# Kernel optimization log

Measured on AMD Instinct MI355X. Metric: run time of the kernel, lower is better.

The kernel has to match this reference:

```python
"""Two-layer interleaved hybrid trunk for a chunk-causal streaming encoder.

Layer i uses token mixer (i mod 2): 0 -> differential attention (Diff-Transformer),
1 -> DSA sparse attention (lightning indexer + top-k gathered keys). Every layer is
pre-RMSNorm token mixer + residual, then pre-RMSNorm squared-ReLU MLP + residual.
All softmax mixers use QK-norm and partial rotary (first quarter of each head dim,
theta=500000). Mixing is chunk-causal with chunks of 64 frames.

Inputs:  x (BATCH, SEQ, D_MODEL) float32, positions (BATCH, SEQ) int32, parameters
         stacked per mixer type (leading dim = number of layers using that mixer).
Output:  (BATCH, SEQ, D_MODEL)
"""
import math
import jax, jax.numpy as jnp
from jax import lax

D_MODEL = 1024
BATCH = 2
SEQ = 8192
DEPTH = 2

CHUNK = 64
Q_BLOCK = 128
ROPE_THETA = 500000.0
ROPE_FRACTION = 4
NORM_EPS = 1e-6
N_MIXERS = 2
DIFF_HEAD_DIM = 64
DIFF_HEADS = D_MODEL // (2 * DIFF_HEAD_DIM)
DIFF_V_DIM = 2 * DIFF_HEAD_DIM
DSA_HEAD_DIM = 64
DSA_HEADS = D_MODEL // DSA_HEAD_DIM
DSA_Q_RANK = D_MODEL // 4
IDX_HEADS = 8
IDX_DIM = 64
TOPK_MAX = 256
D_FF = 4 * D_MODEL

N_DIFF_LAYERS = (DEPTH + 1) // 2
N_DSA_LAYERS = DEPTH // 2


def rms_norm(x, g=None):
    xf = x.astype(jnp.float32)
    y = xf * lax.rsqrt(jnp.mean(xf * xf, axis=-1, keepdims=True) + NORM_EPS)
    if g is not None:
        y = y * g.astype(jnp.float32)
    return y.astype(x.dtype)


def rope_tables(positions, head_dim):
    rot = head_dim // ROPE_FRACTION
    inv = ROPE_THETA ** (-jnp.arange(0, rot, 2, dtype=jnp.float32) / rot)
    ang = positions.astype(jnp.float32)[..., None] * inv
    return jnp.cos(ang)[:, :, None, :], jnp.sin(ang)[:, :, None, :]


def apply_partial_rope(x, cos, sin):
    half = cos.shape[-1]
    rot = 2 * half
    x1 = x[..., :half].astype(jnp.float32)
    x2 = x[..., half:rot].astype(jnp.float32)
    r = jnp.concatenate([x1 * cos - x2 * sin, x2 * cos + x1 * sin], axis=-1).astype(x.dtype)
    return jnp.concatenate([r, x[..., rot:]], axis=-1)


def diff_attention(h, w_in, q_g, k_g, lam_q1, lam_k1, lam_q2, lam_k2, subln_g, w_out,
                   cos, sin, lam_init):
    B, S, _ = h.shape
    H, d = DIFF_HEADS, DIFF_HEAD_DIM
    proj = h @ w_in
    q, k, v = jnp.split(proj, [2 * H * d, 4 * H * d], axis=-1)
    q = apply_partial_rope(rms_norm(q.reshape(B, S, 2 * H, d), q_g), cos, sin) * (d ** -0.5)
    k = apply_partial_rope(rms_norm(k.reshape(B, S, 2 * H, d), k_g), cos, sin)
    q = q.reshape(B, S, H, 2, d)
    k = k.reshape(B, S, H, 2, d)
    v = v.reshape(B, S, H, DIFF_V_DIM)
    lam = (jnp.exp(jnp.sum(lam_q1.astype(jnp.float32) * lam_k1.astype(jnp.float32)))
           - jnp.exp(jnp.sum(lam_q2.astype(jnp.float32) * lam_k2.astype(jnp.float32)))
           + lam_init)
    n_blocks = S // Q_BLOCK
    key_chunk = jnp.arange(S) // CHUNK
    q_blocks = q.reshape(B, n_blocks, Q_BLOCK, H, 2, d).swapaxes(0, 1)

    def block(args):
        qb, start = args
        q_chunk = (start + jnp.arange(Q_BLOCK)) // CHUNK
        mask = key_chunk[None, :] <= q_chunk[:, None]
        s = jnp.einsum('bqhcd,bkhcd->bhcqk', qb, k).astype(jnp.float32)
        p = jax.nn.softmax(jnp.where(mask, s, -jnp.inf), axis=-1)
        a = p[:, :, 0] - lam * p[:, :, 1]
        return jnp.einsum('bhqk,bkhe->bqhe', a.astype(v.dtype), v)

    o = lax.map(block, (q_blocks, jnp.arange(n_blocks) * Q_BLOCK))
    o = o.swapaxes(0, 1).reshape(B, S, H, DIFF_V_DIM)
    o = rms_norm(o, subln_g) * (1.0 - lam_init)
    return o.reshape(B, S, H * DIFF_V_DIM) @ w_out


def dsa_attention(h, w_in, cq_g, w_uq, w_uq_idx, q_g, k_g, w_out, cos, sin):
    B, S, _ = h.shape
    H, d, R, HI, DI = DSA_HEADS, DSA_HEAD_DIM, DSA_Q_RANK, IDX_HEADS, IDX_DIM
    proj = h @ w_in
    c_q, k, v, k_idx, w_idx = jnp.split(
        proj, [R, R + H * d, R + 2 * H * d, R + 2 * H * d + DI], axis=-1)
    c_q = rms_norm(c_q, cq_g)
    q = (c_q @ w_uq).reshape(B, S, H, d)
    q_idx = apply_partial_rope((c_q @ w_uq_idx).reshape(B, S, HI, DI), cos, sin)
    k_idx = apply_partial_rope(rms_norm(k_idx)[:, :, None, :], cos, sin)[:, :, 0]
    w_idx = w_idx * ((HI ** -0.5) * (DI ** -0.5))
    q = apply_partial_rope(rms_norm(q, q_g), cos, sin) * (d ** -0.5)
    k = apply_partial_rope(rms_norm(k.reshape(B, S, H, d), k_g), cos, sin)
    v = v.reshape(B, S, H, d)
    topk = min(TOPK_MAX, S // 4)
    n_blocks = S // Q_BLOCK
    key_chunk = jnp.arange(S) // CHUNK
    qb_all = q.reshape(B, n_blocks, Q_BLOCK, H, d).swapaxes(0, 1)
    qib_all = q_idx.reshape(B, n_blocks, Q_BLOCK, HI, DI).swapaxes(0, 1)
    wb_all = w_idx.reshape(B, n_blocks, Q_BLOCK, HI).swapaxes(0, 1)
    gather = jax.vmap(lambda arr, ids: arr[ids])

    def block(args):
        qb, qib, wb, start = args
        q_chunk = (start + jnp.arange(Q_BLOCK)) // CHUNK
        mask = key_chunk[None, :] <= q_chunk[:, None]
        dots = jnp.einsum('bqhe,bke->bqhk', qib, k_idx).astype(jnp.float32)
        score = jnp.einsum('bqh,bqhk->bqk', wb.astype(jnp.float32), jax.nn.relu(dots))
        score = jnp.where(mask, score, -jnp.inf)
        vals, idx = lax.top_k(score, topk)
        valid = jnp.isfinite(vals)
        kg = gather(k, idx)
        vg = gather(v, idx)
        s = jnp.einsum('bqhd,bqkhd->bhqk', qb, kg).astype(jnp.float32)
        p = jax.nn.softmax(jnp.where(valid[:, None], s, -jnp.inf), axis=-1)
        return jnp.einsum('bhqk,bqkhd->bqhd', p.astype(vg.dtype), vg)

    o = lax.map(block, (qb_all, qib_all, wb_all, jnp.arange(n_blocks) * Q_BLOCK))
    o = o.swapaxes(0, 1).reshape(B, S, H * d)
    return o @ w_out


def sq_relu_mlp(h, w1, w2):
    u = jax.nn.relu(h @ w1)
    return (u * u) @ w2


def setup_inputs(seed: int = 0) -> dict:
    key = jax.random.key(seed)
    ks = iter(jax.random.split(key, 32))
    D = D_MODEL

    def nrm(shape, scale):
        return jax.random.normal(next(ks), shape, jnp.float32) * scale

    def gain(shape):
        return 1.0 + nrm(shape, 0.02)

    nA, nB = N_DIFF_LAYERS, N_DSA_LAYERS
    dsa_in = DSA_Q_RANK + 2 * DSA_HEADS * DSA_HEAD_DIM + IDX_DIM + IDX_HEADS
    x = nrm((BATCH, SEQ, D), 1.0)
    offset = jax.random.randint(next(ks), (BATCH, 1), 0, 4096, dtype=jnp.int32)
    positions = (offset + jnp.arange(SEQ, dtype=jnp.int32)[None, :]).astype(jnp.int32)
    return {
        "x": x,
        "positions": positions,
        "norm_mix": gain((DEPTH, D)),
        "norm_mlp": gain((DEPTH, D)),
        "mlp_w1": nrm((DEPTH, D, D_FF), D ** -0.5),
        "mlp_w2": nrm((DEPTH, D_FF, D), D_FF ** -0.5),
        "diff_w_in": nrm((nA, D, 6 * DIFF_HEADS * DIFF_HEAD_DIM), D ** -0.5),
        "diff_q_norm": gain((nA, DIFF_HEAD_DIM)),
        "diff_k_norm": gain((nA, DIFF_HEAD_DIM)),
        "diff_lam_q1": nrm((nA, DIFF_HEAD_DIM), 0.1),
        "diff_lam_k1": nrm((nA, DIFF_HEAD_DIM), 0.1),
        "diff_lam_q2": nrm((nA, DIFF_HEAD_DIM), 0.1),
        "diff_lam_k2": nrm((nA, DIFF_HEAD_DIM), 0.1),
        "diff_subln": gain((nA, DIFF_V_DIM)),
        "diff_w_out": nrm((nA, DIFF_HEADS * DIFF_V_DIM, D), (DIFF_HEADS * DIFF_V_DIM) ** -0.5),
        "dsa_w_in": nrm((nB, D, dsa_in), D ** -0.5),
        "dsa_cq_norm": gain((nB, DSA_Q_RANK)),
        "dsa_w_uq": nrm((nB, DSA_Q_RANK, DSA_HEADS * DSA_HEAD_DIM), DSA_Q_RANK ** -0.5),
        "dsa_w_uq_idx": nrm((nB, DSA_Q_RANK, IDX_HEADS * IDX_DIM), DSA_Q_RANK ** -0.5),
        "dsa_q_norm": gain((nB, DSA_HEAD_DIM)),
        "dsa_k_norm": gain((nB, DSA_HEAD_DIM)),
        "dsa_w_out": nrm((nB, DSA_HEADS * DSA_HEAD_DIM, D), (DSA_HEADS * DSA_HEAD_DIM) ** -0.5),
    }


def reference(x, positions, norm_mix, norm_mlp, mlp_w1, mlp_w2,
              diff_w_in, diff_q_norm, diff_k_norm, diff_lam_q1, diff_lam_k1,
              diff_lam_q2, diff_lam_k2, diff_subln, diff_w_out,
              dsa_w_in, dsa_cq_norm, dsa_w_uq, dsa_w_uq_idx, dsa_q_norm, dsa_k_norm,
              dsa_w_out):
    cos, sin = rope_tables(positions, DIFF_HEAD_DIM)
    for i in range(DEPTH):
        h = rms_norm(x, norm_mix[i])
        j = i // N_MIXERS
        if i % N_MIXERS == 0:
            lam_init = 0.8 - 0.6 * math.exp(-0.3 * i)
            mix = diff_attention(h, diff_w_in[j], diff_q_norm[j], diff_k_norm[j],
                                 diff_lam_q1[j], diff_lam_k1[j], diff_lam_q2[j],
                                 diff_lam_k2[j], diff_subln[j], diff_w_out[j],
                                 cos, sin, lam_init)
        else:
            mix = dsa_attention(h, dsa_w_in[j], dsa_cq_norm[j], dsa_w_uq[j],
                                dsa_w_uq_idx[j], dsa_q_norm[j], dsa_k_norm[j],
                                dsa_w_out[j], cos, sin)
        x = x + mix
        x = x + sq_relu_mlp(rms_norm(x, norm_mlp[i]), mlp_w1[i], mlp_w2[i])
    return x
```

## Files before the change

### kernel.hip

```cpp
#include <hip/hip_runtime.h>
#include <stdint.h>
#include <math.h>
#include <stdio.h>
#ifndef PROBE_PHASE
#define PROBE_PHASE (-1)
#endif
#define LAS __attribute__((address_space(3)))
#define GAS __attribute__((address_space(1)))
typedef unsigned short bf16_t;
typedef short bf16x8 __attribute__((ext_vector_type(8)));
typedef float f32x4 __attribute__((ext_vector_type(4)));
typedef float f32x16 __attribute__((ext_vector_type(16)));
typedef unsigned u32x4 __attribute__((ext_vector_type(4)));
typedef unsigned u32x2 __attribute__((ext_vector_type(2)));

constexpr int BATCH = 2, SEQ = 8192, DM = 1024, DFF = 4096, TOK = BATCH * SEQ;
constexpr float EPS = 1e-6f;
constexpr float LOG2E = 1.4426950408889634f;
constexpr int NIN1 = 2376, NIN1P = 2560;
constexpr size_t MiB = 1u << 20;
constexpr size_t WS_XB = 0, WS_Q = 32 * MiB, WS_K = 64 * MiB, WS_V = 96 * MiB, WS_U = 32 * MiB;
constexpr size_t WS_CQ = 160 * MiB, WS_QI = 168 * MiB, WS_KI = 184 * MiB, WS_MASK = 186 * MiB;
constexpr size_t WS_CS = 204 * MiB, WS_MISC = 205 * MiB, WS_PART = 206 * MiB, WS_CQP = 207 * MiB, WS_WIDX = 207 * MiB + 256 * 1024;
constexpr size_t WS_QIN = WS_MISC + 512 * 1024;
// ... 140 lines not shown
#pragma unroll
            for (int b = 0; b < 2; ++b)
#pragma unroll
                for (int m = 0; m < 4; ++m)
#pragma unroll
                    for (int n = 0; n < 2; ++n) acc[a][b][m][n] = (f32x4){0.f, 0.f, 0.f, 0.f};
        cur = nxt; cA = nA; cB = nB; ++ui;
        if constexpr (ALIGN_EPI) { if (wr == 1) PG8_BAR; }
    }
    PG8_WAIT_V(0);
    if constexpr (!ALIGN_EPI) { if (wr == 0) PG8_BAR; }
    PG8_BAR;
    if constexpr (Epi::AFTER_DRAIN) { E.fused(acc, cur, wr, wc, fr, fq, lds, wid, lane); S.done(cur); }
#undef PG8_SA
#undef PG8_SB
#undef PG8_STAGE
#undef PG8_LDA
#undef PG8_LDB
#undef PG8_MMA
#undef PG8_WAIT_V
#undef PG8_WAIT_L
#undef PG8_BAR
#undef PG8_SCHED
}
}
typedef f32x4 acc_t[2][2][4][2];

__device__ __forceinline__ float rstd_from_parts16(const float* __restrict__ part, int row) {
    const f32x4* p = (const f32x4*)(part + (size_t)row * 16);
    const f32x4 a = p[0], b = p[1], c = p[2], d = p[3];
    const float s = ((a[0] + a[1]) + (a[2] + a[3])) + ((b[0] + b[1]) + (b[2] + b[3])) + ((c[0] + c[1]) + (c[2] + c[3])) + ((d[0] + d[1]) + (d[2] + d[3]));
    return 1.0f / sqrtf(s * (1.0f / 1024.0f) + EPS);
}
__device__ __forceinline__ float quad_sum(float s) { s += __shfl_xor(s, 16); s += __shfl_xor(s, 32); return s; }
__device__ __forceinline__ float sumsq16(const f32x4 (&v)[2][2]) {
    float s = 0.f;
#pragma unroll
    for (int bj = 0; bj < 2; ++bj)
#pragma unroll
        for (int n = 0; n < 2; ++n) s += (v[bj][n][0] * v[bj][n][0] + v[bj][n][1] * v[bj][n][1]) + (v[bj][n][2] * v[bj][n][2] + v[bj][n][3] * v[bj][n][3]);
    return s;
}
__device__ __forceinline__ void head_norm_rope(f32x4 (&v)[2][2], bool do_norm, bool use_gain, const f32x4 (&g)[2][2], const float* __restrict__ cs_row, int fq, float scale) {
    if (do_norm) {
        const float ss = quad_sum(sumsq16(v));
        const float rn = 1.0f / sqrtf(ss * (1.0f / 64.0f) + EPS);
#pragma unroll
        for (int bj = 0; bj < 2; ++bj)
#pragma unroll
            for (int n = 0; n < 2; ++n) { v[bj][n] = v[bj][n] * rn; if (use_gain) v[bj][n] = v[bj][n] * g[bj][n]; }
    }
    if (fq == 0) {
        const f32x4* c4 = (const f32x4*)cs_row;
#pragma unroll
        for (int n = 0; n < 2; ++n) {
            const f32x4 c = c4[n], s = c4[2 + n];
            const f32x4 x1 = v[0][n], x2 = v[1][n];
            v[0][n] = x1 * c - x2 * s;
            v[1][n] = x2 * c + x1 * s;
        }
    }
    if (scale != 1.0f) {
#pragma unroll
        for (int bj = 0; bj < 2; ++bj)
#pragma unroll
            for (int n = 0; n < 2; ++n) v[bj][n] = v[bj][n] * scale;
    }
}
__device__ __forceinline__ void store_bf16x16(bf16_t* p, const f32x4 (&v)[2][2]) {
#pragma unroll
    for (int bj = 0; bj < 2; ++bj) {
        u32x4 w; w.x = cvt_pk_bf16(v[bj][0][0], v[bj][0][1]); w.y = cvt_pk_bf16(v[bj][0][2], v[bj][0][3]); w.z = cvt_pk_bf16(v[bj][1][0], v[bj][1][1]); w.w = cvt_pk_bf16(v[bj][1][2], v[bj][1][3]);
        *(u32x4*)(p + 8 * bj) = w;
    }
}
__device__ __forceinline__ void load_gain16(f32x4 (&g)[2][2], const float* __restrict__ gp, int fq) {
#pragma unroll
    for (int bj = 0; bj < 2; ++bj)
#pragma unroll
        for (int n = 0; n < 2; ++n) g[bj][n] = *(const f32x4*)(gp + 16 * fq + 8 * bj + 4 * n);
}

struct EpiQKV0 {
    static constexpr bool PERM = false, AFTER_DRAIN = false;
    const float* part; const float* cs; const float* qg; const float* kg; bf16_t* QKV; size_t stride; float qscale;
    __device__ __forceinline__ void operator()(const acc_t& acc, const pg8::Unit& u, int wr, int wc, int fr, int fq) const {
        const int kind = u.pn >> 2, head = (u.pn & 3) * 4 + wc;
        bf16_t* dst = QKV + (size_t)kind * stride + head * 64 + 16 * fq;
        f32x4 g[2][2] = {};
        if (kind < 2) load_gain16(g, kind == 0 ? qg : kg, fq);
#pragma unroll
        for (int ai = 0; ai < 2; ++ai)
#pragma unroll
            for (int m = 0; m < 4; ++m) {
                const int row = u.pm * 256 + ai * 128 + wr * 64 + m * 16 + fr;
                const float rs = rstd_from_parts16(part, row);
                f32x4 v[2][2];
#pragma unroll
                for (int bj = 0; bj < 2; ++bj)
#pragma unroll
                    for (int n = 0; n < 2; ++n) v[bj][n] = acc[ai][bj][m][n] * rs;
                if (kind < 2) head_norm_rope(v, true, true, g, cs + (size_t)row * 16, fq, kind == 0 ? qscale : 1.0f);
                store_bf16x16(dst + (size_t)row * DM, v);
            }
    }
};
struct EpiResid {
    static constexpr bool PERM = false, AFTER_DRAIN = false;
    const float* R; float* out; bf16_t* xb; float* part;
    __device__ __forceinline__ void operator()(const acc_t& acc, const pg8::Unit& u, int wr, int wc, int fr, int fq) const {
        const int col0 = u.pn * 256 + wc * 64 + 16 * fq;
#pragma unroll
        for (int ai = 0; ai < 2; ++ai)
#pragma unroll
            for (int m = 0; m < 4; ++m) {
                const int row = u.pm * 256 + ai * 128 + wr * 64 + m * 16 + fr;
                const size_t off = (size_t)row * DM + col0;
                f32x4 v[2][2];
#pragma unroll
                for (int bj = 0; bj < 2; ++bj)
#pragma unroll
                    for (int n = 0; n < 2; ++n) v[bj][n] = *(const f32x4*)(R + off + 8 * bj + 4 * n) + acc[ai][bj][m][n];
#pragma unroll
                for (int bj = 0; bj < 2; ++bj)
#pragma unroll
                    for (int n = 0; n < 2; ++n) *(f32x4*)(out + off + 8 * bj + 4 * n) = v[bj][n];
                if (xb) store_bf16x16(xb + off, v);
                if (part) { const float ss = quad_sum(sumsq16(v)); if (fq == 0) part[(size_t)row * 16 + u.pn * 4 + wc] = ss; }
            }
    }
};
struct EpiUp {
    static constexpr bool PERM = false, AFTER_DRAIN = false;
    const float* part; bf16_t* U;
    __device__ __forceinline__ void operator()(const acc_t& acc, const pg8::Unit& u, int wr, int wc, int fr, int fq) const {
        const int col0 = u.pn * 256 + wc * 64 + 16 * fq;
#pragma unroll
        for (int ai = 0; ai < 2; ++ai)
#pragma unroll
            for (int m = 0; m < 4; ++m) {
                const int row = u.pm * 256 + ai * 128 + wr * 64 + m * 16 + fr;
                const float rs = rstd_from_parts16(part, row);
                f32x4 v[2][2];
#pragma unroll
                for (int bj = 0; bj < 2; ++bj)
#pragma unroll
                    for (int n = 0; n < 2; ++n) {
                        f32x4 t = acc[ai][bj][m][n] * rs;
#pragma unroll
                        for (int j = 0; j < 4; ++j) { const float r = fmaxf(t[j], 0.f); t[j] = r * r; }
                        v[bj][n] = t;
                    }
                store_bf16x16(U + (size_t)row * DFF + col0, v);
            }
    }
};
struct EpiIn1 {
    static constexpr bool PERM = false, AFTER_DRAIN = false;
    const float* part; const float* cs; const float* kg; bf16_t* CQ; float* cqp; bf16_t* K; bf16_t* V; bf16_t* KI; float* widx; float wscale;
    __device__ __forceinline__ void operator()(const acc_t& acc, const pg8::Unit& u, int wr, int wc, int fr, int fq) const {
        const int pn = u.pn;
        if (pn == 9 && wc >= 2) return;
        f32x4 g[2][2] = {};
        if (pn >= 1 && pn <= 4) load_gain16(g, kg, fq);
#pragma unroll
        for (int ai = 0; ai < 2; ++ai)
#pragma unroll
            for (int m = 0; m < 4; ++m) {
                const int row = u.pm * 256 + ai * 128 + wr * 64 + m * 16 + fr;
                const float rs = rstd_from_parts16(part, row);
                f32x4 v[2][2];
#pragma unroll
                for (int bj = 0; bj < 2; ++bj)
#pragma unroll
                    for (int n = 0; n < 2; ++n) v[bj][n] = acc[ai][bj][m][n] * rs;
                if (pn == 0) {
                    store_bf16x16(CQ + (size_t)row * 256 + wc * 64 + 16 * fq, v);
                    const float ss = quad_sum(sumsq16(v)); if (fq == 0) cqp[(size_t)row * 4 + wc] = ss;
                } else if (pn <= 4) {
                    head_norm_rope(v, true, true, g, cs + (size_t)row * 16, fq, 1.0f);
                    store_bf16x16(K + (size_t)row * DM + ((pn - 1) * 4 + wc) * 64 + 16 * fq, v);
                } else if (pn <= 8) {
                    store_bf16x16(V + (size_t)row * DM + ((pn - 5) * 4 + wc) * 64 + 16 * fq, v);
                } else if (wc == 0) {
                    head_norm_rope(v, true, false, g, cs + (size_t)row * 16, fq, 1.0f);
                    store_bf16x16(KI + (size_t)row * 64 + 16 * fq, v);
                } else if (fq == 0) {
                    *(f32x4*)(widx + (size_t)row * 8) = v[0][0] * wscale; *(f32x4*)(widx + (size_t)row * 8 + 4) = v[0][1] * wscale;
                }
            }
    }
};
struct EpiQup {
    static constexpr bool PERM = false, AFTER_DRAIN = false;
    const float* cqp; const float* cs; const float* qg; const float* widx; bf16_t* Q; bf16_t* QI; float* qin; float qscale;
    __device__ __forceinline__ void operator()(const acc_t& acc, const pg8::Unit& u, int wr, int wc, int fr, int fq) const {
        const int pn = u.pn;
        f32x4 g[2][2] = {};
        if (pn < 4) load_gain16(g, qg, fq);
#pragma unroll
        for (int ai = 0; ai < 2; ++ai)
#pragma unroll
            for (int m = 0; m < 4; ++m) {
                const int row = u.pm * 256 + ai * 128 + wr * 64 + m * 16 + fr;
                const f32x4 cp = *(const f32x4*)(cqp + (size_t)row * 4);
                const float rs = 1.0f / sqrtf(((cp[0] + cp[1]) + (cp[2] + cp[3])) * (1.0f / 256.0f) + EPS);
                f32x4 v[2][2];
#pragma unroll
                for (int bj = 0; bj < 2; ++bj)
#pragma unroll
                    for (int n = 0; n < 2; ++n) v[bj][n] = acc[ai][bj][m][n] * rs;
                if (pn < 4) {
                    head_norm_rope(v, true, true, g, cs + (size_t)row * 16, fq, qscale);
                    store_bf16x16(Q + (size_t)row * DM + (pn * 4 + wc) * 64 + 16 * fq, v);
                } else {
                    const int hh = (pn - 4) * 4 + wc;
                    head_norm_rope(v, false, false, g, cs + (size_t)row * 16, fq, 1.0f);
                    const float nrm = sqrtf(quad_sum(sumsq16(v)));
                    const float inv = nrm > 0.f ? 1.0f / (8.2f * nrm) : 0.f;
#pragma unroll
                    for (int bj = 0; bj < 2; ++bj)
#pragma unroll
                        for (int n = 0; n < 2; ++n) v[bj][n] = v[bj][n] * inv;
                    store_bf16x16(QI + (size_t)row * 512 + hh * 64 + 16 * fq, v);
                    if (fq == 0) qin[(size_t)row * 8 + hh] = widx[(size_t)row * 8 + hh] * (8.2f * nrm);
                }
            }
    }
};
typedef GAS unsigned gu32;
#define RLX_AGENT __ATOMIC_RELAXED, __HIP_MEMORY_SCOPE_AGENT
#define LDS_WAIT() asm volatile("s_waitcnt lgkmcnt(0)" ::: "memory")
#define VM_WAIT() asm volatile("s_waitcnt vmcnt(0)" ::: "memory")

constexpr int RING_BYTES = 143360;
constexpr int MISC_OFF = RING_BYTES + 320;
constexpr int LDS_BYTES = 147456;
constexpr int NWAVES = 8;

// ... 182 lines not shown
}

constexpr int A0_STAGE = 32768;
template <int VAR = 0> __device__ __forceinline__ void attn0_unit(LAS unsigned char* lds, const int wave, int b, int h, int qb, const bf16_t* Q, const bf16_t* __restrict__ K, const bf16_t* __restrict__ V, bf16_t* O,
                                           float lam, const float* __restrict__ subg, float outscale, bool dry) {
    const int lane = fresh_lane(), r32 = lane & 31, hi = lane >> 5;
    const int cc = wave >> 2, rb = wave & 3;
    const size_t rowbase = (size_t)b * SEQ;
    const int q0 = qb * 128 + rb * 32;
    const int NT = 2 * qb + 2;
    const int mylast = 2 * qb + (rb >> 1);
    const int krow = 8 * wave + (lane >> 3), kch = att_k_src_chunk(krow, lane & 7);
    const bf16_t* ksrc0 = K + (rowbase + krow) * DM + (2 * h + 0) * 64 + kch * 8;
    const bf16_t* ksrc1 = K + (rowbase + krow) * DM + (2 * h + 1) * 64 + kch * 8;
    const int vp0 = wave, vp1 = wave + 8;
    const int vrow0 = 4 * vp0 + (lane >> 4), vrow1 = 4 * vp1 + (lane >> 4), vs = lane & 15;
    const bf16_t* vsrc0 = V + (rowbase + vrow0) * DM + h * 128 + ((((vs >> 2) ^ (vrow0 & 3)) << 2) | (vs & 3)) * 8;
    const bf16_t* vsrc1 = V + (rowbase + vrow1) * DM + h * 128 + ((((vs >> 2) ^ (vrow1 & 3)) << 2) | (vs & 3)) * 8;
    const unsigned ldsb = (unsigned)(unsigned long long)lds;
#define A0_ISSUE(t, st) do { const unsigned sb_ = (unsigned)__builtin_amdgcn_readfirstlane(ldsb + (st) * A0_STAGE); const size_t go_ = (size_t)(t) * 64 * DM; \
        glds16(ksrc0 + go_, sb_ + wave * 1024); glds16(ksrc1 + go_, sb_ + 8192 + wave * 1024); \
        glds16(vsrc0 + go_, sb_ + 16384 + vp0 * 1024); glds16(vsrc1 + go_, sb_ + 16384 + vp1 * 1024); } while (0)
    bf16x8 qr[4];
    { const bf16_t* Qw = Q + (rowbase + q0) * DM + (2 * h + cc) * 64;
#pragma unroll
      for (int d0 = 0; d0 < 4; ++d0) qr[d0] = *(const bf16x8*)(Qw + (size_t)r32 * DM + d0 * 16 + hi * 8); }
    A0_ISSUE(0, 0); A0_ISSUE(1, 1);
    f32x16 o[4]; o[0] = (f32x16){}; o[1] = (f32x16){}; o[2] = (f32x16){}; o[3] = (f32x16){};
    float l = 0.f;
    int koff[4], vboff[4];
    { const int sw = (r32 >> 1) & 7, q4 = (lane & 15) >> 2, vbase = (4 * hi + q4) * 256 + ((lane >> 4) & 1) * 32 + (lane & 3) * 8;
#pragma unroll
      for (int d = 0; d < 4; ++d) { koff[d] = r32 * 128 + (((2 * d + hi) ^ sw) << 4); vboff[d] = vbase + ((d ^ q4) << 6); } }
    bf16x8 pa[4]; pa[0] = (bf16x8){}; pa[1] = (bf16x8){}; pa[2] = (bf16x8){}; pa[3] = (bf16x8){};
    int sk = 0, sv = 3;
    for (int t = 0; t <= NT; ++t) {
        if (t + 1 < NT) ATT_WAIT_BAR_N(4); else ATT_WAIT_BAR();
        if (t + 2 < NT) A0_ISSUE(t + 2, ((sk + 2) & 3));
        if (t <= mylast + 1) {
            const LAS unsigned char* Kslot = lds + sk * A0_STAGE + cc * 8192;
            const LAS unsigned char* Vslot = lds + (t == 0 ? 0 : sv) * A0_STAGE + 16384;
            att_step<4, false, VAR>(o, o[0], pa, l, Kslot, Vslot, koff, vboff, qr, 0u, 0u, t <= mylast);
        }
        sv = sk; sk = (sk + 1) & 3;
    }
#undef A0_ISSUE
    ATT_WAIT_BAR();
    l += __shfl_xor(l, 32);
    LAS float* wsf = (LAS float*)(lds + ATT_SCR + wave * 256);
    if (hi == 0) wsf[r32] = l;
    asm volatile("s_waitcnt lgkmcnt(0)" ::: "memory");
    float rli[16];
#pragma unroll
    for (int r = 0; r < 16; ++r) rli[r] = 1.0f / wsf[crow(r, hi)];
    LAS float* X = (LAS float*)lds;
    if (cc == 1) {
#pragma unroll
        for (int r = 0; r < 16; ++r)
#pragma unroll
            for (int d = 0; d < 4; ++d) X[(rb * 32 + crow(r, hi)) * 128 + d * 32 + r32] = o[d][r] * rli[r];
    }
    ATT_WAIT_BAR();
    if (cc == 0 && !dry) {
        float gsub[4];
#pragma unroll
        for (int d = 0; d < 4; ++d) gsub[d] = subg[d * 32 + r32] * outscale;
#pragma unroll
        for (int r = 0; r < 16; ++r) {
            float v[4]; float ss = 0.f;
#pragma unroll
            for (int d = 0; d < 4; ++d) { v[d] = o[d][r] * rli[r] - lam * X[(rb * 32 + crow(r, hi)) * 128 + d * 32 + r32]; ss += v[d] * v[d]; }
            ss += __shfl_xor(ss, 1); ss += __shfl_xor(ss, 2); ss += __shfl_xor(ss, 4); ss += __shfl_xor(ss, 8); ss += __shfl_xor(ss, 16);
            const float rn = 1.0f / sqrtf(ss * (1.0f / 128.0f) + EPS);
            bf16_t* op = O + (rowbase + q0 + crow(r, hi)) * DM + h * 128 + r32;
#pragma unroll
            for (int d = 0; d < 4; ++d) op[d * 32] = (bf16_t)(cvt_pk_bf16(v[d] * rn * gsub[d], 0.f) & 0xffffu);
        }
    }
    ATT_WAIT_BAR();
// ... 18 lines not shown
constexpr int A1_STAGE = 16384;
constexpr int A1_MASK = ATT_NST * A1_STAGE;
template <int VAR = 0> __device__ __forceinline__ void attn1_unit(LAS unsigned char* lds, const int wave, int b, int h, int qb, const bf16_t* Q, const bf16_t* __restrict__ K, const bf16_t* __restrict__ V, bf16_t* O,
                                           const unsigned long long* __restrict__ MASK, bool dry) {
    const int lane = fresh_lane(), r32 = lane & 31, hi = lane >> 5;
    const size_t rowbase = (size_t)b * SEQ;
    const int q0 = qb * 256 + wave * 32;
    const int NT = 4 * qb + 4;
    const int mylast = 4 * qb + (wave >> 1);
    const int krow = 8 * wave + (lane >> 3);
    const bf16_t* ksrc = K + (rowbase + krow) * DM + h * 64 + att_k_src_chunk(krow, lane & 7) * 8;
    const bf16_t* vsrc = V + (rowbase + krow) * DM + h * 64 + ((lane & 7) ^ (((krow >> 1) & 1) << 2)) * 8;
    const unsigned ldsb = (unsigned)(unsigned long long)lds;
    const unsigned long long* mrow = MASK + (size_t)b * 128 * SEQ + q0;
#define A1_ISSUE(t, st) do { const unsigned sb_ = (unsigned)__builtin_amdgcn_readfirstlane(ldsb + (st) * A1_STAGE); const size_t go_ = (size_t)(t) * 64 * DM; \
        glds16(ksrc + go_, sb_ + wave * 1024); glds16(vsrc + go_, sb_ + 8192 + wave * 1024); \
        glds4((const unsigned*)(mrow + (size_t)(t) * SEQ) + lane, (unsigned)__builtin_amdgcn_readfirstlane(ldsb + A1_MASK + ((st) * NWAVES + wave) * 256)); } while (0)
    bf16x8 qr[4];
    { const bf16_t* Qw = Q + (rowbase + q0) * DM + h * 64;
#pragma unroll
      for (int d0 = 0; d0 < 4; ++d0) qr[d0] = *(const bf16x8*)(Qw + (size_t)r32 * DM + d0 * 16 + hi * 8); }
    A1_ISSUE(0, 0); A1_ISSUE(1, 1);
    f32x16 o[2]; o[0] = (f32x16){}; o[1] = (f32x16){};
    f32x16 ol = (f32x16){};
    float l = 0.f;
    int koff[4], vboff[2];
    { const int sw = (r32 >> 1) & 7, q4 = (lane & 15) >> 2, vbase = (4 * hi + q4) * 128 + ((lane >> 4) & 1) * 32 + (lane & 3) * 8;
#pragma unroll
      for (int d = 0; d < 4; ++d) koff[d] = r32 * 128 + (((2 * d + hi) ^ sw) << 4);
#pragma unroll
      for (int d = 0; d < 2; ++d) vboff[d] = vbase + ((d ^ ((q4 >> 1) & 1)) << 6); }
    bf16x8 pa[4]; pa[0] = (bf16x8){}; pa[1] = (bf16x8){}; pa[2] = (bf16x8){}; pa[3] = (bf16x8){};
    int sk = 0, sv = 3;
    for (int t = 0; t <= NT; ++t) {
        if (VAR & 32) { asm volatile("s_waitcnt vmcnt(0) lgkmcnt(0)" ::: "memory"); } else
        if (t + 1 < NT) ATT_WAIT_BAR_N(3); else ATT_WAIT_BAR();
        if (!(VAR & 64)) if (t + 2 < NT) A1_ISSUE(t + 2, ((sk + 2) & 3));
        const unsigned long long mw = *(const LAS unsigned long long*)(lds + A1_MASK + (sk * NWAVES + wave) * 256 + r32 * 8);
        const unsigned mlo = (unsigned)mw >> (4 * hi), mhi = (unsigned)(mw >> 32) >> (4 * hi);
        if (t <= mylast + 1) {
            const LAS unsigned char* Kslot = lds + sk * A1_STAGE;
            const LAS unsigned char* Vslot = lds + (t == 0 ? 0 : sv) * A1_STAGE + 8192;
            att_step<2, true, VAR>(o, ol, pa, l, Kslot, Vslot, koff, vboff, qr, mlo, mhi, t <= mylast);
        }
        sv = sk; sk = (sk + 1) & 3;
    }
#undef A1_ISSUE
    if (dry) asm volatile("" :: "v"(o[0]), "v"(o[1]), "v"(ol));
    if (!dry)
#pragma unroll
    for (int r = 0; r < 16; ++r) {
        const float rl = 1.0f / ol[r];
        bf16_t* op = O + (rowbase + q0 + crow(r, hi)) * DM + h * 64 + r32;
        op[0] = (bf16_t)(cvt_pk_bf16(o[0][r] * rl, 0.f) & 0xffffu); op[32] = (bf16_t)(cvt_pk_bf16(o[1][r] * rl, 0.f) & 0xffffu);
    }
    (void)l;
    ATT_WAIT_BAR();
}
__device__ __forceinline__ void attn1_phase(LAS unsigned char* lds, const int wave, unsigned char* ws, bool dry) {
    const int G = gridDim.x, bx = blockIdx.x;
    const bf16_t* Q = (const bf16_t*)(ws + WS_Q); const bf16_t* K = (const bf16_t*)(ws + WS_K); const bf16_t* V = (const bf16_t*)(ws + WS_V);
    for (int vb = bx; vb < 256; vb += G) {
        const int x = vb & 7, j = vb >> 3;
#pragma unroll 1
        for (int i = 0; i < 4; ++i) {
            const int jj = (j + 16 * (i >> 1)) & 31, qb = (i & 1) ? 31 - jj : jj, bh = 4 * x + i;
#if defined(PROBE_ATT1_VAR)
            if (dry) attn1_unit<PROBE_ATT1_VAR>(lds, wave, bh >> 4, bh & 15, qb, Q, K, V, (bf16_t*)(ws + WS_Q), (const unsigned long long*)(ws + WS_MASK), dry); else
#endif
            attn1_unit<0>(lds, wave, bh >> 4, bh & 15, qb, Q, K, V, (bf16_t*)(ws + WS_Q), (const unsigned long long*)(ws + WS_MASK), dry);
        }
    }
}
constexpr int IX_NB = 512, IX_HSTR = 513, IX_CAP = 320, IX_BSTR = 257;
constexpr int IX_HIST = 0, IX_CK = 0, IX_CI = 32 * IX_CAP * 4, IX_BM = 66560, IX_META = IX_BM + 32 * IX_BSTR * 4 + 128;
static_assert(IX_CI + 32 * IX_CAP * 2 <= IX_BM && 32 * IX_HSTR * 4 <= IX_BM && IX_META + 512 <= RING_BYTES, "indexer LDS map");

__device__ __forceinline__ void ix_scores(f32x16& sc, const bf16x8 (&kf)[4], const bf16x8 (&qf)[8][4], const bf16x8 (&qc)[4], const float (&ah)[8]) {
    sc = (f32x16){};
#pragma unroll
    for (int s = 0; s < 4; ++s) sc = __builtin_amdgcn_mfma_f32_32x32x16_bf16(kf[s], qc[s], sc, 0, 0, 0);
#pragma unroll
    for (int h = 0; h < 8; ++h) {
        f32x16 d = (f32x16){};
#pragma unroll
        for (int s = 0; s < 4; ++s) d = __builtin_amdgcn_mfma_f32_32x32x16_bf16(kf[s], qf[h][s], d, 0, 0, 0);
        asm volatile("s_nop 15\n\ts_nop 3" : "+v"(d), "+v"(sc));
#pragma unroll
        for (int r = 0; r < 16; ++r) {
            float t = sc[r]; asm("v_fma_f32 %0, %1, |%2|, %0" : "+v"(t) : "v"(ah[h]), "v"(d[r])); sc[r] = t;
        }
        asm volatile("" : "+v"(sc));
        __builtin_amdgcn_sched_barrier(0);
    }
}
__device__ __forceinline__ void ix_combine(bf16x8 (&qc)[4], const bf16x8 (&qf)[8][4], const float (&ah)[8]) {
#pragma unroll
    for (int s = 0; s < 4; ++s) {
        float acc[8];
#pragma unroll
        for (int j = 0; j < 8; ++j) acc[j] = 0.f;
#pragma unroll
        for (int h = 0; h < 8; ++h)
#pragma unroll
            for (int j = 0; j < 8; ++j) acc[j] = __builtin_fmaf(ah[h], __uint_as_float((unsigned)(unsigned short)qf[h][s][j] << 16), acc[j]);
        u32x4 w; w.x = cvt_pk_bf16(acc[0], acc[1]); w.y = cvt_pk_bf16(acc[2], acc[3]); w.z = cvt_pk_bf16(acc[4], acc[5]); w.w = cvt_pk_bf16(acc[6], acc[7]);
        qc[s] = __builtin_bit_cast(bf16x8, w);
    }
}
__device__ __forceinline__ int ix_bin(float sc, float Rs, float scale) {
    const int b = (int)__builtin_fmaf(sc, scale, Rs);
    return b < 0 ? 0 : (b > IX_NB - 1 ? IX_NB - 1 : b);
}
__device__ __forceinline__ void ix_loadk(bf16x8 (&kf)[4], const bf16_t* KIb, int kt, int r32, int hi) {
    const bf16_t* p = KIb + (size_t)(kt * 32 + r32) * 64 + hi * 8;
#pragma unroll
    for (int s = 0; s < 4; ++s) kf[s] = *(const bf16x8*)(p + s * 16);
}

__device__ __forceinline__ void idx_unit(LAS unsigned char* lds, const int wave, unsigned char* ws, int b, int qt, const int dry) {
    const int lane = fresh_lane(), r32 = lane & 31, hi = lane >> 5, tid = wave * 64 + lane;
    const int chunk = qt >> 1;
    const size_t tok0 = (size_t)b * SEQ + (size_t)qt * 32;
    unsigned* MASK32 = (unsigned*)(ws + WS_MASK);
// ... 147 lines not shown
    for (int v = blockIdx.x; v < 256; v += gridDim.x) {
        const int b = v >> 7, j = v & 127;
#pragma unroll 1
        for (int u = 0; u < 2; ++u) idx_unit(lds, wave, ws, b, u ? 255 - j : j, 0);
#if defined(PROBE_IDX_DRY)
#pragma unroll 1
        for (int u = 0; u < 4; ++u) idx_unit(lds, wave, ws, b, (u & 1) ? 255 - j : j, PROBE_IDX_DRY);
#endif
    }
}
struct Args { const float* in[22]; float* out; unsigned char* ws; int ph_lo, ph_hi, coop, pad; };
enum Phase { P_PRO = 0, P_IN0, P_ATT0, P_OUT0, P_UP0, P_DN0, P_IN1, P_QUP, P_IDX, P_ATT1, P_OUT1, P_UP1, P_DN1, P_N, P_BRIDGE = 20 };

template <class Epi> __device__ __forceinline__ void run_gemm(LAS unsigned char* lds, const int wave, const bf16_t* A, const bf16_t* Bt, int N, int K, const Epi& E) {
    pg8::Gemm g{A, Bt, TOK, N, K}; pg8::StaticOrder S; S.init(TOK, N, (int)gridDim.x, (int)blockIdx.x);
    pg8::gemm_phase<Epi, pg8::StaticOrder, true, true>(lds, g, S, E, wave, fresh_lane());
}

__global__ void __launch_bounds__(NWAVES * 64, 2) mk_fwd(Args args) {
    extern __shared__ __attribute__((aligned(16))) unsigned char lds_raw[];
    LAS unsigned char* lds = (LAS unsigned char*)lds_raw;
    const int wave = __builtin_amdgcn_readfirstlane(threadIdx.x >> 6);
    const int G = gridDim.x;
    unsigned char* ws = args.ws;
    const int lo = args.ph_lo, hi = args.ph_hi;
    volatile LAS unsigned* MISC = (volatile LAS unsigned*)(lds + MISC_OFF);
    { const int tid = wave * 64 + fresh_lane(); for (int u = tid; u < (LDS_BYTES - RING_BYTES) / 4; u += NWAVES * 64) ((LAS unsigned*)(lds + RING_BYTES))[u] = 0u; }
    __syncthreads();
    XcdBarrier bar; bar.bar = (unsigned*)(ws + WS_CTL); bar.x = 0; bar.st = nullptr;
    if (args.coop) bar = xcd_barrier_post((unsigned*)(ws + WS_CTL), MISC + 8);
#define IN(k) (lo <= (k) && (k) < hi)
#define NREP(k) ((PROBE_PHASE == (k)) ? 3 : 1)
#define SEAM(k) do { if (args.coop && IN(k) && IN((k) + 1)) xcd_barrier(bar, wave); } while (0)
    bf16_t* XB = (bf16_t*)(ws + WS_XB); bf16_t* QB = (bf16_t*)(ws + WS_Q); bf16_t* KB = (bf16_t*)(ws + WS_K); bf16_t* VB = (bf16_t*)(ws + WS_V); bf16_t* UB = (bf16_t*)(ws + WS_U);
    float* PART = (float*)(ws + WS_PART); float* CS = (float*)(ws + WS_CS); float* LAM = (float*)(ws + WS_MISC);

    if (IN(P_PRO)) for (int rep_ = 0; rep_ < NREP(P_PRO); ++rep_) {
        const int lane = fresh_lane(), tid = wave * 64 + lane;
        LAS float* scr = (LAS float*)(lds + wave * 16384);
        const int gw = blockIdx.x * NWAVES + wave, NGW = G * NWAVES;
        const float* nmix = args.in[2]; const float* nmlp = args.in[3];
        int base = 0;
#define DOJOB(W_, gain_, WT_, K_, N_, Npad_, roff_) do { const int nblk = (Npad_) / 32, nitems = ((K_) / 64) * nblk; \
            for (int it = (gw - base % NGW + NGW) % NGW; it < nitems; it += NGW) p0_transpose_item((W_), (K_), (N_), (gain_), (bf16_t*)(ws + (WT_)), (roff_), scr, it, nblk, lane); \
            base += nitems; } while (0)
        DOJOB(args.in[6], nmix, WS_WIN0, DM, 3072, 3072, 0);
        DOJOB(args.in[14], (const float*)nullptr, WS_WOUT0, DM, DM, DM, 0);
        DOJOB(args.in[4], nmlp, WS_W1_0, DM, DFF, DFF, 0);
        DOJOB(args.in[5], (const float*)nullptr, WS_W2_0, DFF, DM, DM, 0);
        DOJOB(args.in[15], nmix + DM, WS_WIN1, DM, NIN1, NIN1P, 0);
        DOJOB(args.in[17], args.in[16], WS_WUQ, 256, DM, DM, 0);
        DOJOB(args.in[18], args.in[16], WS_WUQ, 256, 512, 512, 1024);
        DOJOB(args.in[21], (const float*)nullptr, WS_WOUT1, DM, DM, DM, 0);
        DOJOB(args.in[4] + (size_t)DM * DFF, nmlp + DM, WS_W1_1, DM, DFF, DFF, 0);
        DOJOB(args.in[5] + (size_t)DM * DFF, (const float*)nullptr, WS_W2_1, DFF, DM, DM, 0);
#undef DOJOB
        if (TOK % (4 * NGW) == 0) { for (int m = gw; m < TOK; m += 4 * NGW) rows_to_bf16<4>(args.in[0], XB, PART, m, NGW, lane); }
        else { for (int m = gw; m < TOK; m += NGW) rows_to_bf16<1>(args.in[0], XB, PART, m, NGW, lane); }
        const int* pos = (const int*)args.in[1];
        for (int t = blockIdx.x * (NWAVES * 64) + tid; t < TOK * 8; t += G * NWAVES * 64) {
            const int tok = t >> 3, i = t & 7;
            const float inv = (float)pow(500000.0, -(double)i / 8.0);
            const float ang = (float)pos[tok] * inv;
            CS[tok * 16 + i] = (float)cos((double)ang); CS[tok * 16 + 8 + i] = (float)sin((double)ang);
        }
        if (blockIdx.x == 0 && tid == 0) {
            float s1 = 0.f, s2 = 0.f;
            for (int i = 0; i < 64; ++i) { s1 += args.in[9][i] * args.in[10][i]; s2 += args.in[11][i] * args.in[12][i]; }
            LAM[0] = expf(s1) - expf(s2) + 0.2f;
        }
    }
    SEAM(P_PRO);
    if (IN(P_BRIDGE)) {
        const int lane = fresh_lane();
        const int gw = blockIdx.x * NWAVES + wave, NGW = G * NWAVES;
        for (int m = gw; m < TOK; m += NGW) rows_to_bf16<1>(args.out, XB, PART, m, NGW, lane);
    }
    if (IN(P_IN0)) { for (int rep_ = 0; rep_ < NREP(P_IN0); ++rep_) { EpiQKV0 E{PART, CS, args.in[7], args.in[8], QB, (size_t)(WS_K - WS_Q) / 2, 0.125f * LOG2E}; run_gemm(lds, wave, XB, (const bf16_t*)(ws + WS_WIN0), 3072, DM, E); } }
    SEAM(P_IN0);
    if (IN(P_ATT0)) { for (int rep_ = NREP(P_ATT0) - 1; rep_ >= 0; --rep_) attn0_phase(lds, wave, ws, args.in[13], rep_ != 0); }
    SEAM(P_ATT0);
    if (IN(P_OUT0)) { for (int rep_ = 0; rep_ < NREP(P_OUT0); ++rep_) { EpiResid E{args.in[0], args.out, XB, PART}; run_gemm(lds, wave, QB, (const bf16_t*)(ws + WS_WOUT0), DM, DM, E); } }
    SEAM(P_OUT0);
    if (IN(P_UP0)) { for (int rep_ = 0; rep_ < NREP(P_UP0); ++rep_) { EpiUp E{PART, UB}; run_gemm(lds, wave, XB, (const bf16_t*)(ws + WS_W1_0), DFF, DM, E); } }
    SEAM(P_UP0);
    if (IN(P_DN0)) { EpiResid E{args.out, args.out, XB, PART}; run_gemm(lds, wave, UB, (const bf16_t*)(ws + WS_W2_0), DM, DFF, E); }
    SEAM(P_DN0);
    if (IN(P_IN1)) { for (int rep_ = 0; rep_ < NREP(P_IN1); ++rep_) { EpiIn1 E{PART, CS, args.in[20], (bf16_t*)(ws + WS_CQ), (float*)(ws + WS_CQP), KB, VB, (bf16_t*)(ws + WS_KI), (float*)(ws + WS_WIDX), 0.35355339059327373f * 0.125f};
        run_gemm(lds, wave, XB, (const bf16_t*)(ws + WS_WIN1), NIN1P, DM, E); } }
    SEAM(P_IN1);
    if (IN(P_QUP)) { for (int rep_ = 0; rep_ < NREP(P_QUP); ++rep_) { EpiQup E{(const float*)(ws + WS_CQP), CS, args.in[19], (const float*)(ws + WS_WIDX), QB, (bf16_t*)(ws + WS_QI), (float*)(ws + WS_QIN), 0.125f * LOG2E};
        run_gemm(lds, wave, (const bf16_t*)(ws + WS_CQ), (const bf16_t*)(ws + WS_WUQ), 1536, 256, E); } }
    SEAM(P_QUP);
    if (IN(P_IDX)) { for (int rep_ = 0; rep_ < NREP(P_IDX); ++rep_) { idx_phase(lds, wave, ws); } }
    SEAM(P_IDX);
    if (IN(P_ATT1)) { for (int rep_ = NREP(P_ATT1) - 1; rep_ >= 0; --rep_) attn1_phase(lds, wave, ws, rep_ != 0); }
    SEAM(P_ATT1);
    if (IN(P_OUT1)) { EpiResid E{args.out, args.out, XB, PART}; run_gemm(lds, wave, QB, (const bf16_t*)(ws + WS_WOUT1), DM, DM, E); }
    SEAM(P_OUT1);
    if (IN(P_UP1)) { for (int rep_ = 0; rep_ < NREP(P_UP1); ++rep_) { EpiUp E{PART, UB}; run_gemm(lds, wave, XB, (const bf16_t*)(ws + WS_W1_1), DFF, DM, E); } }
    SEAM(P_UP1);
    if (IN(P_DN1)) { EpiResid E{args.out, args.out, nullptr, nullptr}; run_gemm(lds, wave, UB, (const bf16_t*)(ws + WS_W2_1), DM, DFF, E); }
#undef IN
#undef SEAM
}

static int g_mk_ready = 0;
static void mk_launch(hipStream_t st, void* const* d_in, void* d_out, void* d_ws, int lo, int hi, int coop) {
    if (!g_mk_ready) { (void)hipFuncSetAttribute((const void*)mk_fwd, hipFuncAttributeMaxDynamicSharedMemorySize, LDS_BYTES); g_mk_ready = 1; }
    Args a{};
    for (int i = 0; i < 22; ++i) a.in[i] = (const float*)d_in[i];
    a.out = (float*)d_out; a.ws = (unsigned char*)d_ws; a.ph_lo = lo; a.ph_hi = hi; a.coop = coop; a.pad = 0;
    hipLaunchKernelGGL(mk_fwd, dim3(256), dim3(NWAVES * 64), LDS_BYTES, st, a);
}

extern "C" void kernel_launch(void* const* d_in, const int* in_sizes, int n_in, void* d_out, int out_size, void* d_ws, size_t ws_size, hipStream_t stream) {
    static int grid = 0;
    if (grid == 0) {
        int dev = 0, cus = 0, per_cu = 0;
        (void)hipGetDevice(&dev);
        (void)hipDeviceGetAttribute(&cus, hipDeviceAttributeMultiprocessorCount, dev);
        (void)hipFuncSetAttribute((const void*)mk_fwd, hipFuncAttributeMaxDynamicSharedMemorySize, LDS_BYTES);
        (void)hipOccupancyMaxActiveBlocksPerMultiprocessor(&per_cu, (const void*)mk_fwd, NWAVES * 64, LDS_BYTES);
        if (per_cu < 1) per_cu = 1;
        if (per_cu > 1) per_cu = 1;
        grid = cus * per_cu; if (grid > 256) grid = 256; if (grid < 1) grid = 1;
        if (ws_size < WS_END) { fprintf(stderr, "kernel_launch: workspace too small (%zu)\n", ws_size); }
    }
    (void)hipMemsetAsync((char*)d_ws + WS_CTL, 0, CTL_BYTES, stream);
    Args a{};
    for (int i = 0; i < 22; ++i) a.in[i] = (const float*)d_in[i];
    a.out = (float*)d_out; a.ws = (unsigned char*)d_ws; a.ph_lo = 0; a.ph_hi = P_N; a.coop = 1; a.pad = 0;
    void* kargs[] = {&a};
// ... 4 lines not shown
```

Measured before the change: 2.074 ms.

## Cache per-row rstd in LDS, prioritize attention waves, software-pipeline indexer MFMAs

GEMM epilogues now compute each row's RMS rstd once per wave and keep it in a small per-wave LDS table, replacing the per-fragment global loads and reductions. The two attention loops raise wave priority with s_setprio for the upper four waves. The indexer score routine is restructured to double-buffer per-head MFMA results, so the abs-FMA accumulation of one head overlaps the MFMAs of the next and the fixed s_nop stalls go away. Costs are extra LDS use at a fixed offset, a possible LDS hazard if that region overlaps the GEMM staging buffers, and more registers for the second accumulator.

```diff
diff --git a/kernel.hip b/kernel.hip
--- a/kernel.hip
+++ b/kernel.hip
@@ -196,6 +196,11 @@
     const float s = ((a[0] + a[1]) + (a[2] + a[3])) + ((b[0] + b[1]) + (b[2] + b[3])) + ((c[0] + c[1]) + (c[2] + c[3])) + ((d[0] + d[1]) + (d[2] + d[3]));
     return 1.0f / sqrtf(s * (1.0f / 1024.0f) + EPS);
 }
+constexpr int EPI_TBL_OFF = 131072;
+__device__ __forceinline__ void fill_rstd16(LAS float* T, const float* __restrict__ part, int pm, int wr, int lane) {
+    const float r0 = rstd_from_parts16(part, pm * 256 + wr * 64 + lane), r1 = rstd_from_parts16(part, pm * 256 + 128 + wr * 64 + lane);
+    T[lane] = r0; T[64 + lane] = r1;
+}
 __device__ __forceinline__ float quad_sum(float s) { s += __shfl_xor(s, 16); s += __shfl_xor(s, 32); return s; }
 __device__ __forceinline__ float sumsq16(const f32x4 (&v)[2][2]) {
     float s = 0.f;
@@ -247,18 +252,19 @@
 
 struct EpiQKV0 {
     static constexpr bool PERM = false, AFTER_DRAIN = false;
-    const float* part; const float* cs; const float* qg; const float* kg; bf16_t* QKV; size_t stride; float qscale;
+    const float* part; const float* cs; const float* qg; const float* kg; bf16_t* QKV; size_t stride; float qscale; LAS float* T;
     __device__ __forceinline__ void operator()(const acc_t& acc, const pg8::Unit& u, int wr, int wc, int fr, int fq) const {
         const int kind = u.pn >> 2, head = (u.pn & 3) * 4 + wc;
         bf16_t* dst = QKV + (size_t)kind * stride + head * 64 + 16 * fq;
         f32x4 g[2][2] = {};
         if (kind < 2) load_gain16(g, kind == 0 ? qg : kg, fq);
+        fill_rstd16(T, part, u.pm, wr, fr + 16 * fq);
 #pragma unroll
         for (int ai = 0; ai < 2; ++ai)
 #pragma unroll
             for (int m = 0; m < 4; ++m) {
                 const int row = u.pm * 256 + ai * 128 + wr * 64 + m * 16 + fr;
-                const float rs = rstd_from_parts16(part, row);
+                const float rs = T[ai * 64 + m * 16 + fr];
                 f32x4 v[2][2];
 #pragma unroll
                 for (int bj = 0; bj < 2; ++bj)
@@ -296,15 +302,16 @@
 };
 struct EpiUp {
     static constexpr bool PERM = false, AFTER_DRAIN = false;
-    const float* part; bf16_t* U;
+    const float* part; bf16_t* U; LAS float* T;
     __device__ __forceinline__ void operator()(const acc_t& acc, const pg8::Unit& u, int wr, int wc, int fr, int fq) const {
         const int col0 = u.pn * 256 + wc * 64 + 16 * fq;
+        fill_rstd16(T, part, u.pm, wr, fr + 16 * fq);
 #pragma unroll
         for (int ai = 0; ai < 2; ++ai)
 #pragma unroll
             for (int m = 0; m < 4; ++m) {
                 const int row = u.pm * 256 + ai * 128 + wr * 64 + m * 16 + fr;
-                const float rs = rstd_from_parts16(part, row);
+                const float rs = T[ai * 64 + m * 16 + fr];
                 f32x4 v[2][2];
 #pragma unroll
                 for (int bj = 0; bj < 2; ++bj)
@@ -321,18 +328,19 @@
 };
 struct EpiIn1 {
     static constexpr bool PERM = false, AFTER_DRAIN = false;
-    const float* part; const float* cs; const float* kg; bf16_t* CQ; float* cqp; bf16_t* K; bf16_t* V; bf16_t* KI; float* widx; float wscale;
+    const float* part; const float* cs; const float* kg; bf16_t* CQ; float* cqp; bf16_t* K; bf16_t* V; bf16_t* KI; float* widx; float wscale; LAS float* T;
     __device__ __forceinline__ void operator()(const acc_t& acc, const pg8::Unit& u, int wr, int wc, int fr, int fq) const {
         const int pn = u.pn;
         if (pn == 9 && wc >= 2) return;
         f32x4 g[2][2] = {};
         if (pn >= 1 && pn <= 4) load_gain16(g, kg, fq);
+        fill_rstd16(T, part, u.pm, wr, fr + 16 * fq);
 #pragma unroll
         for (int ai = 0; ai < 2; ++ai)
 #pragma unroll
             for (int m = 0; m < 4; ++m) {
                 const int row = u.pm * 256 + ai * 128 + wr * 64 + m * 16 + fr;
-                const float rs = rstd_from_parts16(part, row);
+                const float rs = T[ai * 64 + m * 16 + fr];
                 f32x4 v[2][2];
 #pragma unroll
                 for (int bj = 0; bj < 2; ++bj)
@@ -357,18 +365,20 @@
 };
 struct EpiQup {
     static constexpr bool PERM = false, AFTER_DRAIN = false;
-    const float* cqp; const float* cs; const float* qg; const float* widx; bf16_t* Q; bf16_t* QI; float* qin; float qscale;
+    const float* cqp; const float* cs; const float* qg; const float* widx; bf16_t* Q; bf16_t* QI; float* qin; float qscale; LAS float* T;
     __device__ __forceinline__ void operator()(const acc_t& acc, const pg8::Unit& u, int wr, int wc, int fr, int fq) const {
         const int pn = u.pn;
         f32x4 g[2][2] = {};
         if (pn < 4) load_gain16(g, qg, fq);
+        { const int lane = fr + 16 * fq;
+          const f32x4 c0 = *(const f32x4*)(cqp + (size_t)(u.pm * 256 + wr * 64 + lane) * 4), c1 = *(const f32x4*)(cqp + (size_t)(u.pm * 256 + 128 + wr * 64 + lane) * 4);
+          T[lane] = 1.0f / sqrtf(((c0[0] + c0[1]) + (c0[2] + c0[3])) * (1.0f / 256.0f) + EPS); T[64 + lane] = 1.0f / sqrtf(((c1[0] + c1[1]) + (c1[2] + c1[3])) * (1.0f / 256.0f) + EPS); }
 #pragma unroll
         for (int ai = 0; ai < 2; ++ai)
 #pragma unroll
             for (int m = 0; m < 4; ++m) {
                 const int row = u.pm * 256 + ai * 128 + wr * 64 + m * 16 + fr;
-                const f32x4 cp = *(const f32x4*)(cqp + (size_t)row * 4);
-                const float rs = 1.0f / sqrtf(((cp[0] + cp[1]) + (cp[2] + cp[3])) * (1.0f / 256.0f) + EPS);
+                const float rs = T[ai * 64 + m * 16 + fr];
                 f32x4 v[2][2];
 #pragma unroll
                 for (int bj = 0; bj < 2; ++bj)
@@ -617,6 +627,7 @@
     { const int sw = (r32 >> 1) & 7, q4 = (lane & 15) >> 2, vbase = (4 * hi + q4) * 256 + ((lane >> 4) & 1) * 32 + (lane & 3) * 8;
 #pragma unroll
       for (int d = 0; d < 4; ++d) { koff[d] = r32 * 128 + (((2 * d + hi) ^ sw) << 4); vboff[d] = vbase + ((d ^ q4) << 6); } }
+    if (wave >= 4) __builtin_amdgcn_s_setprio(1);
     bf16x8 pa[4]; pa[0] = (bf16x8){}; pa[1] = (bf16x8){}; pa[2] = (bf16x8){}; pa[3] = (bf16x8){};
     int sk = 0, sv = 3;
     for (int t = 0; t <= NT; ++t) {
@@ -630,6 +641,7 @@
         sv = sk; sk = (sk + 1) & 3;
     }
 #undef A0_ISSUE
+    __builtin_amdgcn_s_setprio(0);
     ATT_WAIT_BAR();
     l += __shfl_xor(l, 32);
     LAS float* wsf = (LAS float*)(lds + ATT_SCR + wave * 256);
@@ -714,6 +726,7 @@
       for (int d = 0; d < 2; ++d) vboff[d] = vbase + ((d ^ ((q4 >> 1) & 1)) << 6); }
     bf16x8 pa[4]; pa[0] = (bf16x8){}; pa[1] = (bf16x8){}; pa[2] = (bf16x8){}; pa[3] = (bf16x8){};
     int sk = 0, sv = 3;
+    if (wave >= 4) __builtin_amdgcn_s_setprio(1);
     for (int t = 0; t <= NT; ++t) {
         if (VAR & 32) { asm volatile("s_waitcnt vmcnt(0) lgkmcnt(0)" ::: "memory"); } else
         if (t + 1 < NT) ATT_WAIT_BAR_N(3); else ATT_WAIT_BAR();
@@ -728,6 +741,7 @@
         sv = sk; sk = (sk + 1) & 3;
     }
 #undef A1_ISSUE
+    __builtin_amdgcn_s_setprio(0);
     if (dry) asm volatile("" :: "v"(o[0]), "v"(o[1]), "v"(ol));
     if (!dry)
 #pragma unroll
@@ -758,20 +772,39 @@
 constexpr int IX_HIST = 0, IX_CK = 0, IX_CI = 32 * IX_CAP * 4, IX_BM = 66560, IX_META = IX_BM + 32 * IX_BSTR * 4 + 128;
 static_assert(IX_CI + 32 * IX_CAP * 2 <= IX_BM && 32 * IX_HSTR * 4 <= IX_BM && IX_META + 512 <= RING_BYTES, "indexer LDS map");
 
+__device__ __forceinline__ void ix_abs_fma(f32x16& sc, const f32x16& d, float ah) {
+#pragma unroll
+    for (int r = 0; r < 16; ++r) { float t = sc[r]; asm("v_fma_f32 %0, %1, |%2|, %0" : "+v"(t) : "v"(ah), "v"(d[r])); sc[r] = t; }
+}
 __device__ __forceinline__ void ix_scores(f32x16& sc, const bf16x8 (&kf)[4], const bf16x8 (&qf)[8][4], const bf16x8 (&qc)[4], const float (&ah)[8]) {
     sc = (f32x16){};
 #pragma unroll
     for (int s = 0; s < 4; ++s) sc = __builtin_amdgcn_mfma_f32_32x32x16_bf16(kf[s], qc[s], sc, 0, 0, 0);
-#pragma unroll
-    for (int h = 0; h < 8; ++h) {
-        f32x16 d = (f32x16){};
-#pragma unroll
-        for (int s = 0; s < 4; ++s) d = __builtin_amdgcn_mfma_f32_32x32x16_bf16(kf[s], qf[h][s], d, 0, 0, 0);
-        asm volatile("s_nop 15\n\ts_nop 3" : "+v"(d), "+v"(sc));
-#pragma unroll
-        for (int r = 0; r < 16; ++r) {
-            float t = sc[r]; asm("v_fma_f32 %0, %1, |%2|, %0" : "+v"(t) : "v"(ah[h]), "v"(d[r])); sc[r] = t;
-        }
+    f32x16 d0 = (f32x16){}, d1;
+#pragma unroll
+    for (int s = 0; s < 4; ++s) d0 = __builtin_amdgcn_mfma_f32_32x32x16_bf16(kf[s], qf[0][s], d0, 0, 0, 0);
+    asm volatile("" : "+v"(sc), "+v"(d0));
+    __builtin_amdgcn_sched_barrier(0);
+#pragma unroll
+    for (int h = 0; h < 8; h += 2) {
+        d1 = (f32x16){};
+#pragma unroll
+        for (int s = 0; s < 4; ++s) d1 = __builtin_amdgcn_mfma_f32_32x32x16_bf16(kf[s], qf[h + 1][s], d1, 0, 0, 0);
+        asm volatile("" : "+v"(d1), "+v"(d0), "+v"(sc));
+        __builtin_amdgcn_sched_barrier(0);
+        ix_abs_fma(sc, d0, ah[h]);
+        asm volatile("" : "+v"(sc));
+        __builtin_amdgcn_sched_barrier(0);
+        if (h + 2 < 8) {
+            d0 = (f32x16){};
+#pragma unroll
+            for (int s = 0; s < 4; ++s) d0 = __builtin_amdgcn_mfma_f32_32x32x16_bf16(kf[s], qf[h + 2][s], d0, 0, 0, 0);
+            asm volatile("" : "+v"(d0), "+v"(d1), "+v"(sc));
+        } else {
+            asm volatile("s_nop 15\n\ts_nop 3" : "+v"(d1), "+v"(sc));
+        }
+        __builtin_amdgcn_sched_barrier(0);
+        ix_abs_fma(sc, d1, ah[h + 1]);
         asm volatile("" : "+v"(sc));
         __builtin_amdgcn_sched_barrier(0);
     }
@@ -985,6 +1018,7 @@
 #define IN(k) (lo <= (k) && (k) < hi)
 #define NREP(k) ((PROBE_PHASE == (k)) ? 3 : 1)
 #define SEAM(k) do { if (args.coop && IN(k) && IN((k) + 1)) xcd_barrier(bar, wave); } while (0)
+    LAS float* ETBL = (LAS float*)(lds + EPI_TBL_OFF + wave * 512);
     bf16_t* XB = (bf16_t*)(ws + WS_XB); bf16_t* QB = (bf16_t*)(ws + WS_Q); bf16_t* KB = (bf16_t*)(ws + WS_K); bf16_t* VB = (bf16_t*)(ws + WS_V); bf16_t* UB = (bf16_t*)(ws + WS_U);
     float* PART = (float*)(ws + WS_PART); float* CS = (float*)(ws + WS_CS); float* LAM = (float*)(ws + WS_MISC);
 
@@ -1029,20 +1063,20 @@
         const int gw = blockIdx.x * NWAVES + wave, NGW = G * NWAVES;
         for (int m = gw; m < TOK; m += NGW) rows_to_bf16<1>(args.out, XB, PART, m, NGW, lane);
     }
-    if (IN(P_IN0)) { for (int rep_ = 0; rep_ < NREP(P_IN0); ++rep_) { EpiQKV0 E{PART, CS, args.in[7], args.in[8], QB, (size_t)(WS_K - WS_Q) / 2, 0.125f * LOG2E}; run_gemm(lds, wave, XB, (const bf16_t*)(ws + WS_WIN0), 3072, DM, E); } }
+    if (IN(P_IN0)) { for (int rep_ = 0; rep_ < NREP(P_IN0); ++rep_) { EpiQKV0 E{PART, CS, args.in[7], args.in[8], QB, (size_t)(WS_K - WS_Q) / 2, 0.125f * LOG2E, ETBL}; run_gemm(lds, wave, XB, (const bf16_t*)(ws + WS_WIN0), 3072, DM, E); } }
     SEAM(P_IN0);
     if (IN(P_ATT0)) { for (int rep_ = NREP(P_ATT0) - 1; rep_ >= 0; --rep_) attn0_phase(lds, wave, ws, args.in[13], rep_ != 0); }
     SEAM(P_ATT0);
     if (IN(P_OUT0)) { for (int rep_ = 0; rep_ < NREP(P_OUT0); ++rep_) { EpiResid E{args.in[0], args.out, XB, PART}; run_gemm(lds, wave, QB, (const bf16_t*)(ws + WS_WOUT0), DM, DM, E); } }
     SEAM(P_OUT0);
-    if (IN(P_UP0)) { for (int rep_ = 0; rep_ < NREP(P_UP0); ++rep_) { EpiUp E{PART, UB}; run_gemm(lds, wave, XB, (const bf16_t*)(ws + WS_W1_0), DFF, DM, E); } }
+    if (IN(P_UP0)) { for (int rep_ = 0; rep_ < NREP(P_UP0); ++rep_) { EpiUp E{PART, UB, ETBL}; run_gemm(lds, wave, XB, (const bf16_t*)(ws + WS_W1_0), DFF, DM, E); } }
     SEAM(P_UP0);
     if (IN(P_DN0)) { EpiResid E{args.out, args.out, XB, PART}; run_gemm(lds, wave, UB, (const bf16_t*)(ws + WS_W2_0), DM, DFF, E); }
     SEAM(P_DN0);
-    if (IN(P_IN1)) { for (int rep_ = 0; rep_ < NREP(P_IN1); ++rep_) { EpiIn1 E{PART, CS, args.in[20], (bf16_t*)(ws + WS_CQ), (float*)(ws + WS_CQP), KB, VB, (bf16_t*)(ws + WS_KI), (float*)(ws + WS_WIDX), 0.35355339059327373f * 0.125f};
+    if (IN(P_IN1)) { for (int rep_ = 0; rep_ < NREP(P_IN1); ++rep_) { EpiIn1 E{PART, CS, args.in[20], (bf16_t*)(ws + WS_CQ), (float*)(ws + WS_CQP), KB, VB, (bf16_t*)(ws + WS_KI), (float*)(ws + WS_WIDX), 0.35355339059327373f * 0.125f, ETBL};
         run_gemm(lds, wave, XB, (const bf16_t*)(ws + WS_WIN1), NIN1P, DM, E); } }
     SEAM(P_IN1);
-    if (IN(P_QUP)) { for (int rep_ = 0; rep_ < NREP(P_QUP); ++rep_) { EpiQup E{(const float*)(ws + WS_CQP), CS, args.in[19], (const float*)(ws + WS_WIDX), QB, (bf16_t*)(ws + WS_QI), (float*)(ws + WS_QIN), 0.125f * LOG2E};
+    if (IN(P_QUP)) { for (int rep_ = 0; rep_ < NREP(P_QUP); ++rep_) { EpiQup E{(const float*)(ws + WS_CQP), CS, args.in[19], (const float*)(ws + WS_WIDX), QB, (bf16_t*)(ws + WS_QI), (float*)(ws + WS_QIN), 0.125f * LOG2E, ETBL};
         run_gemm(lds, wave, (const bf16_t*)(ws + WS_CQ), (const bf16_t*)(ws + WS_WUQ), 1536, 256, E); } }
     SEAM(P_QUP);
     if (IN(P_IDX)) { for (int rep_ = 0; rep_ < NREP(P_IDX); ++rep_) { idx_phase(lds, wave, ws); } }
@@ -1051,7 +1085,7 @@
     SEAM(P_ATT1);
     if (IN(P_OUT1)) { EpiResid E{args.out, args.out, XB, PART}; run_gemm(lds, wave, QB, (const bf16_t*)(ws + WS_WOUT1), DM, DM, E); }
     SEAM(P_OUT1);
-    if (IN(P_UP1)) { for (int rep_ = 0; rep_ < NREP(P_UP1); ++rep_) { EpiUp E{PART, UB}; run_gemm(lds, wave, XB, (const bf16_t*)(ws + WS_W1_1), DFF, DM, E); } }
+    if (IN(P_UP1)) { for (int rep_ = 0; rep_ < NREP(P_UP1); ++rep_) { EpiUp E{PART, UB, ETBL}; run_gemm(lds, wave, XB, (const bf16_t*)(ws + WS_W1_1), DFF, DM, E); } }
     SEAM(P_UP1);
     if (IN(P_DN1)) { EpiResid E{args.out, args.out, nullptr, nullptr}; run_gemm(lds, wave, UB, (const bf16_t*)(ws + WS_W2_1), DM, DFF, E); }
 #undef IN
```

Measured after the change: 2.069 ms. Within noise of the previous version (-0.2%).
